# Performance work log

Measured on AMD Instinct MI355X. Metric: run time of the kernel, lower is better.

## Reference

```python
import jax, jax.numpy as jnp
from jax import lax

D_MODEL = 1024
BATCH = 8
SEQ = 2048
DEPTH = 4
DEC_BATCH = 128
DEC_SEQ = 1
PAST_LEN = 16384

N_META = 16
N_MIXERS = 3
N_RET_LAYERS = (DEPTH + N_MIXERS - 1) // N_MIXERS
RET_HEADS = 4
RET_DK = D_MODEL // RET_HEADS
RET_DV = 2 * D_MODEL // RET_HEADS
RET_CHUNK = 128
ROPE_BASE = 10000.0
RWKV_HEAD = 64
RWKV_HEADS = D_MODEL // RWKV_HEAD
RWKV_DECAY_LORA = 64
RWKV_A_LORA = 64
RWKV_GATE_LORA = 160
CONV_WIDTH = 3
D_FF = 4 * D_MODEL
EPS = 1e-6
RWKV_GN_EPS = 64e-5


def rmsnorm(x, g):
    xf = x.astype(jnp.float32)
    y = xf * lax.rsqrt(jnp.mean(xf * xf, axis=-1, keepdims=True) + EPS)
    return (y * g.astype(jnp.float32)).astype(x.dtype)


def rotate_pairs(x, pos):
    inv = 1.0 / (ROPE_BASE ** jnp.linspace(0.0, 1.0, RET_DK // 2, dtype=jnp.float32))
    ang = pos.astype(jnp.float32)[:, None] * inv[None, :]
    cos = jnp.cos(ang)[None, :, None, :]
    sin = jnp.sin(ang)[None, :, None, :]
    xf = x.astype(jnp.float32).reshape(x.shape[:-1] + (RET_DK // 2, 2))
    x1, x2 = xf[..., 0], xf[..., 1]
    return jnp.stack([x1 * cos - x2 * sin, x1 * sin + x2 * cos], axis=-1).reshape(x.shape)


def retention_chunk(S, q, k, v, log_gamma):
    L = q.shape[1]
    idx = jnp.arange(L, dtype=jnp.float32)
    diff = idx[:, None] - idx[None, :]
    mask = jnp.where(diff >= 0, jnp.exp(jnp.maximum(diff, 0.0)[None] * log_gamma[:, None, None]), 0.0)
    scores = jnp.einsum('blhd,bmhd->bhlm', q, k) * mask[None]
    inner = jnp.einsum('bhlm,bmhe->blhe', scores, v)
    q_decay = jnp.exp((idx + 1.0)[:, None] * log_gamma[None, :])
    cross = jnp.einsum('blhd,bhde->blhe', q * q_decay[None, :, :, None], S)
    k_decay = jnp.exp((L - 1.0 - idx)[:, None] * log_gamma[None, :])
    S_new = S * jnp.exp(L * log_gamma)[None, :, None, None] + jnp.einsum('blhd,blhe->bhde', k * k_decay[None, :, :, None], v)
    return S_new, inner + cross


def retention_blocks(S, q, k, v, log_gamma):
    B, T = q.shape[0], q.shape[1]
    n_full = T // RET_CHUNK
    outs = []
    if n_full > 0:
        def to_blocks(a):
            return a[:, :n_full * RET_CHUNK].reshape((B, n_full, RET_CHUNK) + a.shape[2:]).swapaxes(0, 1)

        def step(carry, qkv):
            return retention_chunk(carry, qkv[0], qkv[1], qkv[2], log_gamma)

        S, o = lax.scan(step, S, (to_blocks(q), to_blocks(k), to_blocks(v)))
        outs.append(o.swapaxes(0, 1).reshape(B, n_full * RET_CHUNK, RET_HEADS, RET_DV))
    if T % RET_CHUNK:
        t0 = n_full * RET_CHUNK
        S, o = retention_chunk(S, q[:, t0:], k[:, t0:], v[:, t0:], log_gamma)
        outs.append(o)
    return S, jnp.concatenate(outs, axis=1)


def retention_mixer(xn, S0, pos, lead, w_in, w_out):
    B, T, _ = xn.shape
    hk, hv = RET_HEADS * RET_DK, RET_HEADS * RET_DV
    q, k, v, g = jnp.split(xn @ w_in, [hk, 2 * hk, 2 * hk + hv], axis=-1)
    q = rotate_pairs(q.reshape(B, T, RET_HEADS, RET_DK), pos)
    k = rotate_pairs(k.reshape(B, T, RET_HEADS, RET_DK), pos) * (RET_DK ** -0.5)
    v = v.reshape(B, T, RET_HEADS, RET_DV).astype(jnp.float32)
    log_gamma = jnp.log(1.0 - 2.0 ** (-5.0 - jnp.arange(RET_HEADS, dtype=jnp.float32)))
    S = S0.astype(jnp.float32)
    if lead > 0:
        S, o_lead = retention_chunk(S, q[:, :lead], k[:, :lead], v[:, :lead], log_gamma)
        S, o_rest = retention_blocks(S, q[:, lead:], k[:, lead:], v[:, lead:], log_gamma)
        o = jnp.concatenate([o_lead, o_rest], axis=1)
    else:
        S, o = retention_blocks(S, q, k, v, log_gamma)
    o = o * lax.rsqrt(jnp.mean(o * o, axis=-1, keepdims=True) + EPS)
    y = jax.nn.silu(g.astype(jnp.float32)) * o.reshape(B, T, hv)
    return y.astype(xn.dtype) @ w_out, S.astype(xn.dtype)


def wkv7_scan(S0, r, decay, k, v, kk, a):
    def step(S, inp):
        r_t, w_t, k_t, v_t, kk_t, a_t = inp
        sa = jnp.einsum('bhvk,bhk->bhv', S, -kk_t)
        S = S * w_t[:, :, None, :] + sa[..., None] * (kk_t * a_t)[:, :, None, :] + v_t[..., None] * k_t[:, :, None, :]
        return S, jnp.einsum('bhvk,bhk->bhv', S, r_t)

    xs = tuple(t.swapaxes(0, 1) for t in (r, decay, k, v, kk, a))
    S, y = lax.scan(step, S0, xs)
    return S, y.swapaxes(0, 1)


def rwkv7_mixer(xn, shift_prev, S0, mix, w_rkv, w0, w1, w2, a0, a1, a2, g1, g2, k_k, k_a, r_k, ln_g, ln_b, w_o):
    B, T, D = xn.shape
    H, N = RWKV_HEADS, RWKV_HEAD
    x_prev = jnp.concatenate([shift_prev[:, None].astype(xn.dtype), xn[:, :-1]], axis=1)
    xx = x_prev - xn
    xm = xn[:, :, None, :] + xx[:, :, None, :] * mix[None, None]
    r, k, v = jnp.split(jnp.einsum('btjd,jde->btje', xm[:, :, :3], w_rkv), 3, axis=2)
    r, k, v = r[:, :, 0].astype(jnp.float32), k[:, :, 0].astype(jnp.float32), v[:, :, 0].astype(jnp.float32)
    xw, xa, xg = xm[:, :, 3], xm[:, :, 4], xm[:, :, 5]
    w = -jax.nn.softplus(-(w0 + jnp.tanh(xw @ w1) @ w2).astype(jnp.float32)) - 0.5
    decay = jnp.exp(-jnp.exp(w))
    a = jax.nn.sigmoid((a0 + (xa @ a1) @ a2).astype(jnp.float32))
    g = (jax.nn.sigmoid(xg @ g1) @ g2).astype(jnp.float32)
    kk = (k * k_k.astype(jnp.float32)).reshape(B, T, H, N)
    kk = kk / jnp.maximum(jnp.sqrt(jnp.sum(kk * kk, axis=-1, keepdims=True)), 1e-12)
    k = k * (1.0 + (a - 1.0) * k_a.astype(jnp.float32))
    hs = lambda t: t.reshape(B, T, H, N)
    r, decay, k, v, a = hs(r), hs(decay), hs(k), hs(v), hs(a)
    S, y = wkv7_scan(S0.astype(jnp.float32), r, decay, k, v, kk, a)
    mu = jnp.mean(y, axis=-1, keepdims=True)
    var = jnp.mean((y - mu) ** 2, axis=-1, keepdims=True)
    y = ((y - mu) * lax.rsqrt(var + RWKV_GN_EPS)).reshape(B, T, D) * ln_g.astype(jnp.float32) + ln_b.astype(jnp.float32)
    bonus = jnp.sum(r * k * r_k.astype(jnp.float32)[None, None], axis=-1, keepdims=True) * v
    y = (y + bonus.reshape(B, T, D)) * g
    return y.astype(xn.dtype) @ w_o, xn[:, -1], S.astype(xn.dtype)


def short_conv_mixer(xn, buf, w_in, conv_w, w_out):
    T = xn.shape[1]
    b, c, h = jnp.split(xn @ w_in, 3, axis=-1)
    u = c * h
    up = jnp.concatenate([buf.astype(u.dtype), u], axis=1)
    y = conv_w[0] * up[:, :T] + conv_w[1] * up[:, 1:T + 1] + conv_w[2] * up[:, 2:T + 2]
    return (b * y) @ w_out, up[:, -(CONV_WIDTH - 1):]


def sq_relu_mlp(xn, w1, w2):
    return jnp.square(jax.nn.relu(xn @ w1)) @ w2


def trunk(h, pos, lead, ret_states, rwkv_shift, rwkv_state, conv_buf,
          norm_mix, norm_mlp, norm_final, ret_w_in, ret_w_out,
          rwkv_mix, rwkv_w_rkv, rwkv_w0, rwkv_w1, rwkv_w2, rwkv_a0, rwkv_a1, rwkv_a2,
          rwkv_g1, rwkv_g2, rwkv_k_k, rwkv_k_a, rwkv_r_k, rwkv_ln_g, rwkv_ln_b, rwkv_w_o,
          conv_w_in, conv_w, conv_w_out, mlp_w1, mlp_w2):
    new_ret = []
    for i in range(DEPTH):
        xn = rmsnorm(h, norm_mix[i])
        kind = i % N_MIXERS
        if kind == 0:
            j = i // N_MIXERS
            out, s = retention_mixer(xn, ret_states[j], pos, lead, ret_w_in[j], ret_w_out[j])
            new_ret.append(s)
        elif kind == 1:
            out, rwkv_shift, rwkv_state = rwkv7_mixer(xn, rwkv_shift, rwkv_state, rwkv_mix, rwkv_w_rkv, rwkv_w0, rwkv_w1, rwkv_w2,
                                                      rwkv_a0, rwkv_a1, rwkv_a2, rwkv_g1, rwkv_g2, rwkv_k_k, rwkv_k_a, rwkv_r_k,
                                                      rwkv_ln_g, rwkv_ln_b, rwkv_w_o)
        else:
            out, conv_buf = short_conv_mixer(xn, conv_buf, conv_w_in, conv_w, conv_w_out)
        h = h + out
        h = h + sq_relu_mlp(rmsnorm(h, norm_mlp[i]), mlp_w1[i], mlp_w2[i])
    return rmsnorm(h, norm_final), new_ret, rwkv_shift, rwkv_state, conv_buf


def setup_inputs(seed: int = 0) -> dict:
    key = jax.random.key(seed)
    ks = iter(jax.random.split(key, 48))

    def nrm(shape, scale):
        return jax.random.normal(next(ks), shape, jnp.float32) * scale

    D = D_MODEL
    hk, hv = RET_HEADS * RET_DK, RET_HEADS * RET_DV
    return {
        'x_prompt': nrm((BATCH, SEQ, D), 1.0),
        'x_sample': nrm((DEC_BATCH, DEC_SEQ, D), 1.0),
        'state_ret_l0': nrm((DEC_BATCH, RET_HEADS, RET_DK, RET_DV), 0.5),
        'state_rwkv_shift_l1': nrm((DEC_BATCH, D), 1.0),
        'state_rwkv_wkv_l1': nrm((DEC_BATCH, RWKV_HEADS, RWKV_HEAD, RWKV_HEAD), 0.3),
        'state_conv_l2': nrm((DEC_BATCH, CONV_WIDTH - 1, D), 1.0),
        'state_ret_l3': nrm((DEC_BATCH, RET_HEADS, RET_DK, RET_DV), 0.5),
        'meta_tokens': nrm((N_META, D), 1.0),
        'norm_mix': 1.0 + nrm((DEPTH, D), 0.02),
        'norm_mlp': 1.0 + nrm((DEPTH, D), 0.02),
        'norm_final': 1.0 + nrm((D,), 0.02),
        'ret_w_in': nrm((N_RET_LAYERS, D, 2 * hk + 2 * hv), D ** -0.5),
        'ret_w_out': nrm((N_RET_LAYERS, hv, D), hv ** -0.5),
        'rwkv_mix': jax.random.uniform(next(ks), (6, D), jnp.float32, 0.0, 1.0),
        'rwkv_w_rkv': nrm((3, D, D), D ** -0.5),
        'rwkv_w0': jnp.linspace(-6.0, -1.0, D, dtype=jnp.float32) + nrm((D,), 0.1),
        'rwkv_w1': nrm((D, RWKV_DECAY_LORA), D ** -0.5),
        'rwkv_w2': nrm((RWKV_DECAY_LORA, D), 0.1 * RWKV_DECAY_LORA ** -0.5),
        'rwkv_a0': nrm((D,), 0.1),
        'rwkv_a1': nrm((D, RWKV_A_LORA), D ** -0.5),
        'rwkv_a2': nrm((RWKV_A_LORA, D), 0.5 * RWKV_A_LORA ** -0.5),
        'rwkv_g1': nrm((D, RWKV_GATE_LORA), D ** -0.5),
        'rwkv_g2': nrm((RWKV_GATE_LORA, D), RWKV_GATE_LORA ** -0.5),
        'rwkv_k_k': 0.85 + nrm((D,), 0.05),
        'rwkv_k_a': 1.0 + nrm((D,), 0.05),
        'rwkv_r_k': nrm((RWKV_HEADS, RWKV_HEAD), 0.1),
        'rwkv_ln_g': 1.0 + nrm((D,), 0.02),
        'rwkv_ln_b': nrm((D,), 0.02),
        'rwkv_w_o': nrm((D, D), D ** -0.5),
        'conv_w_in': nrm((D, 3 * D), D ** -0.5),
        'conv_w': nrm((CONV_WIDTH, D), CONV_WIDTH ** -0.5),
        'conv_w_out': nrm((D, D), D ** -0.5),
        'mlp_w1': nrm((DEPTH, D, D_FF), D ** -0.5),
        'mlp_w2': nrm((DEPTH, D_FF, D), D_FF ** -0.5),
    }


def reference(x_prompt, x_sample, state_ret_l0, state_rwkv_shift_l1, state_rwkv_wkv_l1, state_conv_l2, state_ret_l3,
              meta_tokens, norm_mix, norm_mlp, norm_final, ret_w_in, ret_w_out,
              rwkv_mix, rwkv_w_rkv, rwkv_w0, rwkv_w1, rwkv_w2, rwkv_a0, rwkv_a1, rwkv_a2,
              rwkv_g1, rwkv_g2, rwkv_k_k, rwkv_k_a, rwkv_r_k, rwkv_ln_g, rwkv_ln_b, rwkv_w_o,
# ... rest of the reference not shown
```

## Files before the change

kernel.hip:

```cpp
#include <hip/hip_runtime.h>
#include <hip/hip_cooperative_groups.h>
#include <cstdio>
#include <cstdint>
namespace cg = cooperative_groups;
namespace pg8 {
#define PG8_LAS __attribute__((address_space(3)))
typedef unsigned short bf16_t;
typedef short bf16x8 __attribute__((ext_vector_type(8)));
typedef float f32x4 __attribute__((ext_vector_type(4)));
typedef unsigned u32x4 __attribute__((ext_vector_type(4)));
constexpr int BM = 256, BK = 64, HALF = 128, HTB = HALF * BK * 2  , STAGE_BYTES = 8 * HTB, NXCD = 8, WGM = 8;

__host__ __device__ __forceinline__ int lds_byte(int r, int c) { const int st = (r >> 4) * 2 + (c >> 5), rr = r & 15, cc = c & 31, ob = rr * 64 + cc * 2; return st * 1024 + (ob ^ (((ob >> 9) & 1) << 5)); }
__host__ __device__ __forceinline__ void stage_rc(int b, int& R, int& C) { const int st = b / 1024, sb = b % 1024, swz = sb ^ (((sb >> 9) & 1) << 5); R = (st >> 1) * 16 + swz / 64; C = (st & 1) * 32 + (swz % 64) / 2; }
__host__ __device__ __forceinline__ int perm32(int rho) { const int n = rho >> 4, i = rho & 15; return 8 * (i >> 2) + 4 * n + (i & 3); }

struct Unit { int pm, pn, k0, nt; };
struct Gemm { const bf16_t* A; const bf16_t* Bt; int M, N, K; };

struct StaticOrder {
    int nM, nN, nwg, G, c;
    __host__ __device__ void init(int M, int N, int G_, int c_) { nM = M / BM; nN = N / BM; nwg = nM * nN; G = G_; c = c_; }
    __host__ __device__ __forceinline__ bool next(int i, Unit& u) const {
        const long L = (long)i * G + c; if (L >= nwg) return false;
// ... 470 lines not shown
__device__ __forceinline__ void xcd_barrier(const XcdBarrier& b) {
    asm volatile("s_waitcnt vmcnt(0)" ::: "memory");
    __syncthreads();
    if (threadIdx.x == 0) {
        unsigned* bar = b.bar;
        __builtin_amdgcn_s_waitcnt(0);
        unsigned nloc = b.st[0], nx = b.st[1];
        if (nloc == 0u) { xcd_barrier_complete(bar, b.x, nloc, nx); b.st[0] = nloc; b.st[1] = nx; }
        const unsigned old = xb_add(&bar[XB_XSUB(b.x)], 1u);
        const unsigned gen = old / nloc;
        if (old + 1u == (gen + 1u) * nloc) {
            __builtin_amdgcn_fence(__ATOMIC_RELEASE, "agent");
            asm volatile("s_waitcnt vmcnt(0)" ::: "memory");
            const unsigned og = xb_add(&bar[XB_TOP], 1u);
            const unsigned tg = og / nx;
            if (og + 1u == (tg + 1u) * nx) xb_add(&bar[XB_TOPGEN], 1u);
            else XB_SPIN(xb_ld(&bar[XB_TOPGEN]) == tg, bar);
            __builtin_amdgcn_fence(__ATOMIC_ACQUIRE, "agent");
            xb_add(&bar[XB_XGEN(b.x)], 1u);
            asm volatile("s_waitcnt vmcnt(0)" ::: "memory");
        } else {
            XB_SPIN(xb_ld(&bar[XB_XGEN(b.x)]) == gen, bar);
            __builtin_amdgcn_fence(__ATOMIC_ACQUIRE, "agent");
            asm volatile("s_waitcnt vmcnt(0)" ::: "memory");
        }
    }
    __syncthreads();
}

struct KArgs { const float* in[34]; float* out; unsigned char* ws; int ph_lo, ph_hi, coop, pad; int rep[8]; };

__global__ void __launch_bounds__(512, 2) fwd_kernel(KArgs a) {
    extern __shared__ __attribute__((aligned(16))) unsigned char lds_raw[];
    LAS unsigned char* lds = (LAS unsigned char*)lds_raw;
    cg::grid_group grid = cg::this_grid();
    const int tid0 = threadIdx.x, wave = __builtin_amdgcn_readfirstlane(tid0 >> 6);
    const int G = gridDim.x, bid = blockIdx.x, gw = bid * 8 + wave, NGW = G * 8;
    unsigned char* ws = a.ws; float* out = a.out;
    float* H = (float*)(ws + WS_H); bf16* XN = (bf16*)(ws + WS_XN);
    const float* rope = (const float*)(ws + WS_ROPE);
    const int lo = a.ph_lo, hi = a.ph_hi; const bool coop = a.coop != 0;
    volatile LAS unsigned* MISC = (volatile LAS unsigned*)(lds + LDS_MISC);
    if (tid0 == 0) { MISC[0] = 0u; MISC[1] = 0u; }
    __syncthreads();
    XcdBarrier xbar = xcd_barrier_post((unsigned*)(ws + WS_BAR), MISC);
    int pc = 0;
#define PH_BEGIN(cat) if (pc >= lo && pc < hi) { for (int rep_ = 0; rep_ < a.rep[cat]; ++rep_) { int tid = tid0; asm volatile("" : "+v"(tid)); const int lane = tid & 63; (void)lane;
#define PH_END   __syncthreads(); } if (coop && pc + 1 < hi) { if (a.coop == 2) grid.sync();     \
        xcd_barrier(xbar); if (a.rep[5] > 1) xcd_barrier(xbar); } } ++pc;

    PH_BEGIN(0)
    {
        LAS bf16* scr = (LAS bf16*)(lds + wave * 9216);
        for (int it = gw; ; it += NGW) {
            int r = it; bool did = false; const float* jW = nullptr; bf16* jWT = nullptr; int jK = 0, jN = 0, jld = 0, jrow = 0, jk0 = 0, jn0 = 0;
#define TRJOB(Wp, K_, N_, KP_, NP_, WTp, LDK_, ROWEXPR) if (!did) { const int nnb = (NP_) / 64, cnt = ((KP_) / 64) * nnb; \
                if (r < cnt) { const int kb = r / nnb, nb = r - kb * nnb, n0 = nb * 64; jW = (Wp); jK = (K_); jN = (N_); jWT = (WTp); jld = (LDK_); jrow = (ROWEXPR) + n0; jk0 = kb * 64; jn0 = n0; did = true; } else r -= cnt; }
            TRJOB(a.in[11], D, NRI, D, NRI, (bf16*)(ws + WS_RI0), D, 0)
            TRJOB(a.in[11] + (size_t)D * NRI, D, NRI, D, NRI, (bf16*)(ws + WS_RI1), D, 0)
            TRJOB(a.in[12], HV, D, HV, D, (bf16*)(ws + WS_RO0), HV, 0)
            TRJOB(a.in[12] + (size_t)HV * D, HV, D, HV, D, (bf16*)(ws + WS_RO1), HV, 0)
            TRJOB(a.in[14], D, D, D, D, (bf16*)(ws + WS_RW1), D, 0)
            TRJOB(a.in[14] + (size_t)D * D, D, D, D, D, (bf16*)(ws + WS_RW1), D, 1024)
            TRJOB(a.in[14] + (size_t)2 * D * D, D, D, D, D, (bf16*)(ws + WS_RW1), D, 2048)
            TRJOB(a.in[16], D, 64, D, 256, (bf16*)(ws + WS_RW1), D, 3072)
            TRJOB(a.in[19], D, 64, D, 256, (bf16*)(ws + WS_RW1), D, 3328)
            TRJOB(a.in[21], D, 160, D, 256, (bf16*)(ws + WS_RW1), D, 3584)
            TRJOB(a.in[17], 64, D, 256, D, (bf16*)(ws + WS_RW2), 256, 0)
            TRJOB(a.in[20], 64, D, 256, D, (bf16*)(ws + WS_RW2), 256, 1024)
            TRJOB(a.in[22], 160, D, 256, D, (bf16*)(ws + WS_RW2), 256, 2048)
            TRJOB(a.in[28], D, D, D, D, (bf16*)(ws + WS_RWO), D, 0)
            TRJOB(a.in[29], D, 3072, D, 3072, (bf16*)(ws + WS_CIN), D, cin_row(n0) - n0)
            TRJOB(a.in[31], D, D, D, D, (bf16*)(ws + WS_COUT), D, 0)
#pragma unroll 1
            for (int l = 0; l < 4; ++l) {
                TRJOB(a.in[32] + (size_t)l * D * FF, D, FF, D, FF, (bf16*)(ws + WS_M1 + (size_t)l * al((size_t)FF * D * 2)), D, 0)
                TRJOB(a.in[33] + (size_t)l * D * FF, FF, D, FF, D, (bf16*)(ws + WS_M2 + (size_t)l * al((size_t)FF * D * 2)), FF, 0)
            }
#undef TRJOB
            if (!did) break;
            tr_item(jW, jK, jN, jWT, jld, jrow, jk0, jn0, scr, lane);
        }
        for (int e = bid * 512 + tid; e < 2065 * 128; e += G * 512) {
            const int p = e >> 7, i = e & 127;
            const float x = (float)i / 127.0f;
            const float inv = 1.0f / (float)exp((double)x * 9.210340371976184);
            const float ang = (float)(p == TP ? 16384 : p) * inv;
            double rev = (double)ang * 0.15915494309189535; rev -= rint(rev);
            const float fr = (float)rev;
            ((f32x2*)(ws + WS_ROPE))[e] = (f32x2){__builtin_amdgcn_cosf(fr), __builtin_amdgcn_sinf(fr)};
        }
        for (int m = gw; m < M; m += NGW) {
            const float* src;
            if (m < MP) { const int b = m / TP, t = m - b * TP; src = t < 16 ? a.in[7] + (size_t)t * D : a.in[0] + ((size_t)b * 2048 + (t - 16)) * D; }
            else src = a.in[1] + (size_t)(m - MP) * D;
            const f32x4* xr = (const f32x4*)src + lane; f32x4* hr = (f32x4*)(H + (size_t)m * D) + lane;
#pragma unroll
            for (int j = 0; j < 4; ++j) hr[64 * j] = xr[64 * j];
            f32x4 v[4]; rms_row(src, a.in[8], lane, v); store_row_bf16(XN + (size_t)m * D, lane, v);
        }
    }
    PH_END

#pragma unroll 1
    for (int layer = 0; layer < 4; ++layer) {
        const int kind = layer % 3;
        const bf16* outA; const bf16* outB; int outK;
        if (kind == 0) {
            const int jr = layer / 3;
            bf16 *Qb = (bf16*)(ws + RB_Q), *Kb = (bf16*)(ws + RB_K), *KTD = (bf16*)(ws + RB_KTD), *VT = (bf16*)(ws + RB_VT), *SG = (bf16*)(ws + RB_SG), *OB = (bf16*)(ws + RB_OB), *Y = (bf16*)(ws + RB_Y);
            float* VS = (float*)(ws + RB_VS);
            outA = Y; outB = (const bf16*)(ws + (jr ? WS_RO1 : WS_RO0)); outK = HV;
            PH_BEGIN(4)
            {
                pg8::Gemm g{XN, (const bf16*)(ws + (jr ? WS_RI1 : WS_RI0)), M, NRI, D}; pg8::StaticOrder S; S.init(M, NRI, G, bid);
                EpiRetIn E{Qb, Kb, KTD, VT, SG, VS, rope};
                pg8::gemm_phase<EpiRetIn, pg8::StaticOrder, true, true>(lds, g, S, E);
            }
            PH_END
            PH_BEGIN(1)
            {
                const float* S0in = a.in[jr ? 6 : 2];
                float* Sp_out = out + (jr ? O_R3P : O_R0P); float* Ss_out = out + (jr ? O_R3S : O_R0S);
                const int l32 = lane & 31, hi = lane >> 5, w = wave;
                LAS bf16* P = (LAS bf16*)lds;
                LAS bf16* ST = (LAS bf16*)(lds + 34816);
                for (int item = bid; item < 256; item += G) {
                    const int b = item >> 5, h = (item >> 3) & 3, es = item & 7;
                    const float lg2 = __log2f(1.f - __builtin_amdgcn_exp2f(-(float)(5 + h)));
                    const unsigned char* qbytes = (const unsigned char*)(Qb + (size_t)(b * TP) * D + h * 256);
                    const unsigned char* kbytes = (const unsigned char*)(Kb + (size_t)(b * TP) * D + h * 256);
                    const bf16* ktd = KTD + (size_t)((b * 4 + h) * 256) * TP;
                    const bf16* vt = VT + (size_t)((b * 4 + h) * 512 + es * 64) * TP;
                    LAS unsigned char* QH = lds;
                    LAS unsigned char* KH = lds + 34816;
                    LAS unsigned char* STb = lds + 69632;
                    LAS unsigned char* VTs = lds + 103424;
                    f32x16 S2[2];
#pragma unroll
                    for (int i = 0; i < 16; ++i) { S2[0][i] = 0.f; S2[1][i] = 0.f; }
                    for (int i = tid; i < 33792 / 16; i += 512) *(LAS u32x4*)(STb + i * 16) = (u32x4){0u, 0u, 0u, 0u};
                    const u32x4 z4 = {0u, 0u, 0u, 0u};
                    u32x4 rq[4], rk[4], rv[2];
#define RET_T0(cc) ((cc) == 0 ? 0 : 16 + 128 * ((cc) - 1))
#define RET_L(cc)  ((cc) == 0 ? 16 : 128)
#define LOADQK(cc, dh) do { const int t0c_ = RET_T0(cc), Lc_ = RET_L(cc); _Pragma("unroll") for (int i_ = 0; i_ < 4; ++i_) { const int id_ = tidc + 512 * i_, row_ = id_ >> 4, c16_ = id_ & 15; const bool ok_ = row_ < Lc_; \
        const size_t off_ = (size_t)(t0c_ + (ok_ ? row_ : 0)) * 2048 + (dh) * 256 + c16_ * 16; rq[i_] = *(const u32x4*)(qbytes + off_); rk[i_] = *(const u32x4*)(kbytes + off_); if (!ok_) { rq[i_] = z4; rk[i_] = z4; } } } while (0)
#define STOREQK() do { _Pragma("unroll") for (int i_ = 0; i_ < 4; ++i_) { const int id_ = tidc + 512 * i_, row_ = id_ >> 4, c16_ = id_ & 15; *(LAS u32x4*)(QH + row_ * 272 + c16_ * 16) = rq[i_]; *(LAS u32x4*)(KH + row_ * 272 + c16_ * 16) = rk[i_]; } } while (0)
#define LOADV(cc) do { const int t0c_ = RET_T0(cc), Lc_ = RET_L(cc); _Pragma("unroll") for (int i_ = 0; i_ < 2; ++i_) { const int id_ = tidc + 512 * i_, row_ = id_ >> 4, c16_ = id_ & 15; const bool ok_ = c16_ * 8 < Lc_; \
        rv[i_] = *(const u32x4*)(vt + (size_t)row_ * TP + t0c_ + (ok_ ? c16_ * 8 : 0)); if (!ok_) rv[i_] = z4; } } while (0)
#define STOREV() do { _Pragma("unroll") for (int i_ = 0; i_ < 2; ++i_) { const int id_ = tidc + 512 * i_, row_ = id_ >> 4, c16_ = id_ & 15; *(LAS u32x4*)(VTs + row_ * 272 + c16_ * 16) = rv[i_]; } } while (0)
                    { const int tidc = tid; LOADQK(0, 0); LOADV(0); }
                    const int lt = w >> 1, ei = w & 1;
                    __syncthreads();
#pragma unroll 1
                    for (int c = 0; c < 17; ++c) {
                        const int t0 = RET_T0(c), L = RET_L(c);
                        int tl_ = tid; asm volatile("" : "+v"(tl_));
                        const int tidc = tl_, l32 = tidc & 31, hi = (tidc >> 5) & 1, lrow = 32 * lt + l32, erow = 32 * ei + l32;
                        const bool act = 32 * lt < L;
                        f32x16 accP[2], aX;
#pragma unroll
                        for (int i = 0; i < 16; ++i) { accP[0][i] = 0.f; accP[1][i] = 0.f; aX[i] = 0.f; }
#pragma unroll
                        for (int dh = 0; dh < 2; ++dh) {
                            STOREQK(); if (dh == 0) STOREV();
                            if (dh == 0) LOADQK(c, 1); else if (c < 16) { LOADQK(c + 1, 0); LOADV(c + 1); }
                            __syncthreads();
                            if (act) {
                                const LAS unsigned char* qrow = QH + lrow * 272 + 16 * hi;
#pragma unroll
                                for (int j = 0; j < 2; ++j) { const int mt = 2 * (w & 1) + j;
                                    if (mt <= lt && 32 * mt < L) { const LAS unsigned char* krow = KH + (32 * mt + l32) * 272 + 16 * hi;
#pragma unroll 4
                                        for (int s = 0; s < 8; ++s) { const bf16x8 kf = *(const LAS bf16x8*)(krow + 32 * s), qf = *(const LAS bf16x8*)(qrow + 32 * s); accP[j] = MFMA32(kf, qf, accP[j]); } } }
                                const LAS unsigned char* srow = STb + erow * 528 + 256 * dh + 16 * hi;
#pragma unroll 4
                                for (int s = 0; s < 8; ++s) { const bf16x8 sf = *(const LAS bf16x8*)(srow + 32 * s), qf = *(const LAS bf16x8*)(qrow + 32 * s); aX = MFMA32(sf, qf, aX); }
                            }
                            __syncthreads();
                        }
                        bf16x8 kc[8];
                        { const bf16* kp = ktd + (size_t)(32 * w + l32) * TP + t0 + 8 * hi; const int nkc = L >> 4;
#pragma unroll
                          for (int s = 0; s < 8; ++s) kc[s] = *(const bf16x8*)(kp + (s < nkc ? 16 * s : 0)); }
                        if (act) {
#pragma unroll
                            for (int j = 0; j < 2; ++j) { const int mt = 2 * (w & 1) + j;
                                if (mt <= lt && 32 * mt < L) {
#pragma unroll
                                    for (int gq = 0; gq < 4; ++gq) { float o[4];
#pragma unroll
                                        for (int i = 0; i < 4; ++i) { const int mm = 32 * mt + 8 * gq + 4 * hi + i; const int df = lrow - mm;
                                            o[i] = df >= 0 ? accP[j][gq * 4 + i] * __builtin_amdgcn_exp2f((float)df * lg2) : 0.f; }
                                        u32x2 wv; wv.x = cvt_pk_bf16(o[0], o[1]); wv.y = cvt_pk_bf16(o[2], o[3]);
                                        *(LAS u32x2*)(KH + lrow * 272 + (32 * mt + 8 * gq + 4 * hi) * 2) = wv; } } }
                        }
                        __syncthreads();
                        if (act) {
                            f32x16 aI;
#pragma unroll
                            for (int i = 0; i < 16; ++i) aI[i] = 0.f;
                            const int nk = (32 * (lt + 1) < L ? 32 * (lt + 1) : L) >> 4;
#pragma unroll 2
                            for (int s = 0; s < nk; ++s) { const bf16x8 fa = *(const LAS bf16x8*)(VTs + erow * 272 + (16 * s + 8 * hi) * 2), fb = *(const LAS bf16x8*)(KH + lrow * 272 + (16 * s + 8 * hi) * 2); aI = MFMA32(fa, fb, aI); }
                            const float qd = __builtin_amdgcn_exp2f((float)(lrow + 1) * lg2);
                            if (lrow < L) {
                                bf16* op = OB + (size_t)(b * TP + t0 + lrow) * HV + h * 512 + es * 64 + 32 * ei + 4 * hi;
#pragma unroll
                                for (int gq = 0; gq < 4; ++gq) {
                                    u32x2 wv; wv.x = cvt_pk_bf16(aI[gq * 4 + 0] + qd * aX[gq * 4 + 0], aI[gq * 4 + 1] + qd * aX[gq * 4 + 1]);
                                    wv.y = cvt_pk_bf16(aI[gq * 4 + 2] + qd * aX[gq * 4 + 2], aI[gq * 4 + 3] + qd * aX[gq * 4 + 3]);
                                    *(u32x2*)(op + 8 * gq) = wv; }
                            }
                        }
                        {
                            const float gl = __builtin_amdgcn_exp2f((float)L * lg2);
                            S2[0] = S2[0] * gl; S2[1] = S2[1] * gl;
                            const int nkc = L >> 4;
#pragma unroll
                            for (int s = 0; s < 8; ++s) if (s < nkc) {
                                const bf16x8 fb0 = *(const LAS bf16x8*)(VTs + l32 * 272 + (16 * s + 8 * hi) * 2), fb1 = *(const LAS bf16x8*)(VTs + (32 + l32) * 272 + (16 * s + 8 * hi) * 2);
                                S2[0] = MFMA32(kc[s], fb0, S2[0]); S2[1] = MFMA32(kc[s], fb1, S2[1]); }
                        }
                        __syncthreads();
                        if (c < 16) {
#pragma unroll
                            for (int e2 = 0; e2 < 2; ++e2)
#pragma unroll
                                for (int gq = 0; gq < 4; ++gq) {
                                    u32x2 wv; wv.x = cvt_pk_bf16(S2[e2][gq * 4 + 0], S2[e2][gq * 4 + 1]); wv.y = cvt_pk_bf16(S2[e2][gq * 4 + 2], S2[e2][gq * 4 + 3]);
                                    *(LAS u32x2*)(STb + (32 * e2 + l32) * 528 + (32 * w + 8 * gq + 4 * hi) * 2) = wv; }
                        }
                    }
#undef LOADQK
#undef STOREQK
#undef LOADV
#undef STOREV
                    {
                        float* sp = Sp_out + (size_t)((b * 4 + h) * 256) * 512 + es * 64 + l32;
#pragma unroll
                        for (int e2 = 0; e2 < 2; ++e2)
#pragma unroll
                            for (int r = 0; r < 16; ++r) sp[(size_t)(32 * w + crow(r, hi)) * 512 + 32 * e2] = S2[e2][r];
                    }
                    __syncthreads();
                }
                {
                    LAS float* qk = (LAS float*)(lds + 69632);
                    LAS float* ored = (LAS float*)(lds + 69632 + 2048);
                    for (int item = bid; item < NS * 4; item += G) {
                        const int s = item >> 2, h = item & 3;
                        const float gamma = 1.f - __builtin_amdgcn_exp2f(-(float)(5 + h));
                        __syncthreads();
                        { const int which = tid >> 8, dd = tid & 255; qk[tid] = bf2f((which ? Kb : Qb)[(size_t)(MP + s) * D + h * 256 + dd]); }
                        __syncthreads();
                        const int e4 = (tid & 127) * 4, dg = tid >> 7;
                        const f32x4 v4 = *(const f32x4*)(VS + (size_t)s * HV + h * 512 + e4);
                        const float* sin_ = S0in + (size_t)(s * 4 + h) * 256 * 512 + e4; float* sout = Ss_out + (size_t)(s * 4 + h) * 256 * 512 + e4;
                        f32x4 o4 = {0.f, 0.f, 0.f, 0.f};
#pragma unroll 16
                        for (int i = 0; i < 64; ++i) { const int d = dg * 64 + i;
                            const f32x4 sv = __builtin_nontemporal_load((const f32x4*)(sin_ + (size_t)d * 512));
                            const f32x4 sn = sv * gamma + v4 * qk[256 + d];
                            __builtin_nontemporal_store(sn, (f32x4*)(sout + (size_t)d * 512));
                            o4 = o4 + sn * qk[d]; }
                        *(LAS f32x4*)(ored + dg * 512 + e4) = o4;
                        __syncthreads();
                        if (tid < 128) { const f32x4 r = *(LAS f32x4*)(ored + e4) + *(LAS f32x4*)(ored + 512 + e4) + *(LAS f32x4*)(ored + 1024 + e4) + *(LAS f32x4*)(ored + 1536 + e4);
                            u32x2 wv; wv.x = cvt_pk_bf16(r[0], r[1]); wv.y = cvt_pk_bf16(r[2], r[3]);
                            *(u32x2*)(OB + (size_t)(MP + s) * HV + h * 512 + e4) = wv; }
                    }
                }
            }
            PH_END
            PH_BEGIN(3)
            {
                for (int m = gw; m < M; m += 2 * NGW) {
                    const int m1 = (m + NGW < M) ? m + NGW : m;
                    u32x4 ov[2][4]; float ss[2] = {0.f, 0.f};
#pragma unroll
                    for (int q = 0; q < 2; ++q) { const u32x4* op = (const u32x4*)(OB + (size_t)(q ? m1 : m) * HV) + lane * 4;
#pragma unroll
                        for (int j = 0; j < 4; ++j) ov[q][j] = op[j]; }
#pragma unroll
                    for (int q = 0; q < 2; ++q) {
#pragma unroll
                        for (int j = 0; j < 4; ++j)
#pragma unroll
                            for (int i = 0; i < 4; ++i) { const float x0 = __uint_as_float(ov[q][j][i] << 16), x1 = __uint_as_float(ov[q][j][i] & 0xffff0000u); ss[q] += x0 * x0 + x1 * x1; }
                        ss[q] = sum16(ss[q]); }
#pragma unroll
                    for (int q = 0; q < 2; ++q) { if (q == 1 && m1 == m) break;
                        const int mr = q ? m1 : m; const float rs = 1.0f / sqrtf(ss[q] * (1.f / 512.f) + EPS);
                        const u32x4* gp = (const u32x4*)(SG + (size_t)mr * HV) + lane * 4; u32x4* yp = (u32x4*)(Y + (size_t)mr * HV) + lane * 4;
#pragma unroll
                        for (int j = 0; j < 4; ++j) { const u32x4 gv = gp[j]; u32x4 wv;
#pragma unroll
                            for (int i = 0; i < 4; ++i) { const float x0 = __uint_as_float(ov[q][j][i] << 16), x1 = __uint_as_float(ov[q][j][i] & 0xffff0000u);
                                const float g0 = __uint_as_float(gv[i] << 16), g1 = __uint_as_float(gv[i] & 0xffff0000u);
                                wv[i] = cvt_pk_bf16(x0 * rs * g0, x1 * rs * g1); }
                            yp[j] = wv; } }
                }
            }
            PH_END
        } else if (kind == 1) {
            bf16* XM = (bf16*)(ws + WB_XM); float* RKV = (float*)(ws + WB_RKV); bf16* L1 = (bf16*)(ws + WB_L1); float* DAG = (float*)(ws + WB_DAG);
            float* YR = (float*)(ws + WB_YR); bf16* Y = (bf16*)(ws + WB_Y);
            outA = Y; outB = (const bf16*)(ws + WS_RWO); outK = D;
            PH_BEGIN(4)
            {
                pg8::Gemm g{XM, (const bf16*)(ws + WS_RW1), 6 * M, 3840, D}; StackOrder S; S.base.init(M, 3840, G, bid); S.mode = 1;
                EpiRw1 E{RKV, L1};
                pg8::gemm_phase<EpiRw1, StackOrder, true, true>(lds, g, S, E);
            }
            PH_END
            PH_BEGIN(4)
            {
                int K2 = 256; asm volatile("" : "+s"(K2));
                pg8::Gemm g{L1, (const bf16*)(ws + WS_RW2), 3 * M, 3072, K2}; StackOrder S; S.base.init(M, 3072, G, bid); S.mode = 2;
                EpiRw2 E{DAG, a.in[15], a.in[18]};
                pg8::gemm_phase<EpiRw2, StackOrder, true, true>(lds, g, S, E);
            }
            PH_END
            PH_BEGIN(2)
            {
                const float *Rr = RKV, *Kr = RKV + (size_t)M * D, *Vr = RKV + (size_t)2 * M * D, *DEC = DAG, *AAp = DAG + (size_t)M * D;
                const float *k_k = a.in[23], *k_a = a.in[24]; float* RKb = (float*)(ws + WB_L1);
                LAS float* ob = (LAS float*)lds;
                const int pair = (tid >> 4) & 15, p = tid & 15; const bool cw = tid < 256;
                const int st_ld = tid >> 5, kq = tid & 31;
                for (int item = bid; item < 2 * NB * 32; item += G) {
                    const int seq = item >> 5, h = (item >> 1) & 15, half = item & 1;
                    const bool indep = seq >= NB; const int s0 = (seq - NB) * 16;
                    const int T = indep ? 16 : TP; const int rowbase = indep ? MP + s0 : seq * TP;
                    const int vrow = half * 32 + 2 * pair, ch = h * 64;
                    f32x4 Sa = (f32x4){0.f, 0.f, 0.f, 0.f}, Sb = Sa;
                    const float* sin_ = a.in[4] + (size_t)(s0 * 16 + h) * 4096 + vrow * 64 + 4 * p; float* sout_ = out + O_WKS + (size_t)(s0 * 16 + h) * 4096 + vrow * 64 + 4 * p;
                    const f32x2 rk2 = *(const f32x2*)(a.in[25] + ch + 2 * kq);
                    const f32x2 kk2 = *(const f32x2*)(k_k + ch + 2 * kq), ka2 = *(const f32x2*)(k_a + ch + 2 * kq);
                    f32x2 lr, lk, lv, ld, la;
                    { const int t = st_ld; const bool ok = t < T; const size_t off = (size_t)(rowbase + (ok ? t : 0)) * D + ch + 2 * kq;
                      lr = *(const f32x2*)(Rr + off); lk = *(const f32x2*)(Kr + off); lv = *(const f32x2*)(Vr + off); ld = *(const f32x2*)(DEC + off); la = *(const f32x2*)(AAp + off); }
                    const int nch = (T + 15) >> 4;
                    __syncthreads();
#pragma unroll 1
                    for (int cidx = 0; cidx < nch; ++cidx) {
                        LAS float* B = ob + (cidx & 1) * 6144;
                        {
                            f32x2 kkv = lk * kk2; float ssq = kkv.x * kkv.x + kkv.y * kkv.y;
                            ssq = sum16(ssq); { const int si = __builtin_bit_cast(int, ssq); ssq += __builtin_bit_cast(float, __builtin_amdgcn_ds_swizzle(si, 0x401F)); }
                            const float nrm = fmaxf(sqrtf(ssq), 1e-12f); kkv = kkv * (1.f / nrm);
                            const f32x2 km = lk * (1.f + (la - 1.f) * ka2), kav = kkv * la;
                            { float rkp = lr.x * km.x * rk2.x + lr.y * km.y * rk2.y; rkp = sum16(rkp); { const int si = __builtin_bit_cast(int, rkp); rkp += __builtin_bit_cast(float, __builtin_amdgcn_ds_swizzle(si, 0x401F)); }
                              const int tt = cidx * 16 + st_ld; if (kq == 0 && half == 0 && tt < T) RKb[(size_t)(rowbase + tt) * 16 + h] = rkp; }
                            const int o = st_ld * 64 + 2 * kq;
                            *(LAS f32x2*)(B + o) = ld; *(LAS f32x2*)(B + 1024 + o) = kkv; *(LAS f32x2*)(B + 2048 + o) = kav; *(LAS f32x2*)(B + 3072 + o) = km; *(LAS f32x2*)(B + 4096 + o) = lr; *(LAS f32x2*)(B + 5120 + o) = lv;
                        }
                        if (cidx + 1 < nch) { const int t = (cidx + 1) * 16 + st_ld; const bool ok = t < T; const size_t off = (size_t)(rowbase + (ok ? t : 0)) * D + ch + 2 * kq;
                            lr = *(const f32x2*)(Rr + off); lk = *(const f32x2*)(Kr + off); lv = *(const f32x2*)(Vr + off); ld = *(const f32x2*)(DEC + off); la = *(const f32x2*)(AAp + off); }
                        __syncthreads();
                        const int t0 = cidx * 16;
                        f32x2 ykeep = {0.f, 0.f}; f32x4 nSa = Sa, nSb = Sb;
#define SCAN_STEP(st, IND) { if (IND) { Sa = nSa; Sb = nSb; const int sn_ = (st) < 15 ? (st) + 1 : 15; nSa = *(const f32x4*)(sin_ + (size_t)sn_ * 65536); nSb = *(const f32x4*)(sin_ + (size_t)sn_ * 65536 + 64); }     \
                            const LAS float* bs = B + (st) * 64 + 4 * p; \
                            const f32x4 w4 = *(const LAS f32x4*)bs, kk4 = *(const LAS f32x4*)(bs + 1024), ka4 = *(const LAS f32x4*)(bs + 2048), km4 = *(const LAS f32x4*)(bs + 3072), r4 = *(const LAS f32x4*)(bs + 4096); \
                            const f32x2 vv = *(const LAS f32x2*)(B + 5120 + (st) * 64 + vrow); \
                            float sa0 = (Sa.x * kk4.x + Sa.y * kk4.y) + (Sa.z * kk4.z + Sa.w * kk4.w), sa1 = (Sb.x * kk4.x + Sb.y * kk4.y) + (Sb.z * kk4.z + Sb.w * kk4.w); \
                            sa0 = -sum16(sa0); sa1 = -sum16(sa1); \
                            Sa = Sa * w4 + ka4 * sa0 + km4 * vv.x; Sb = Sb * w4 + ka4 * sa1 + km4 * vv.y; \
                            float y0 = (Sa.x * r4.x + Sa.y * r4.y) + (Sa.z * r4.z + Sa.w * r4.w), y1 = (Sb.x * r4.x + Sb.y * r4.y) + (Sb.z * r4.z + Sb.w * r4.w); \
                            y0 = sum16(y0); y1 = sum16(y1); \
                            if (p == (st)) { ykeep.x = y0; ykeep.y = y1; } \
                            if (IND) { *(f32x4*)(sout_ + (size_t)(st) * 65536) = Sa; *(f32x4*)(sout_ + (size_t)(st) * 65536 + 64) = Sb; } }
                        if (cw) {
                            if (!indep) {
#pragma unroll
                                for (int st = 0; st < 16; ++st) SCAN_STEP(st, false)
                            } else {
                                nSa = *(const f32x4*)sin_; nSb = *(const f32x4*)(sin_ + 64);
#pragma unroll 1
                                for (int st = 0; st < 16; ++st) SCAN_STEP(st, true)
                            }
                            *(f32x2*)(YR + (size_t)(rowbase + t0 + p) * D + ch + vrow) = ykeep;
                        }
#undef SCAN_STEP
                    }
                    if (!indep && cw) { float* so = out + O_WKP + (size_t)(seq * 16 + h) * 4096 + vrow * 64 + 4 * p; *(f32x4*)so = Sa; *(f32x4*)(so + 64) = Sb; }
                    __syncthreads();
                }
            }
            PH_END
            PH_BEGIN(3)
            {
                const float *Vr = RKV + (size_t)2 * M * D; const bf16* GB = (const bf16*)(DAG + (size_t)2 * M * D); const float* RKb = (const float*)(ws + WB_L1);
                const float *ln_g = a.in[26], *ln_b = a.in[27];
                for (int m = gw; m < M; m += NGW) {
                    const size_t off = (size_t)m * D + lane * 16; const int c0 = lane * 16;
                    f32x4 y[4]; float s1 = 0.f;
                    const float rk = RKb[(size_t)m * 16 + (lane >> 2)];
                    const u32x4 g0 = *(const u32x4*)(GB + off), g1 = *(const u32x4*)(GB + off + 8);
#pragma unroll
                    for (int j = 0; j < 4; ++j) { y[j] = *(const f32x4*)(YR + off + 4 * j); s1 += (y[j].x + y[j].y) + (y[j].z + y[j].w); }
                    s1 = sum4(s1);
// ... 177 lines not shown
```

Before: 4.308 ms.

## Interleave sample-group retention state update into the prompt chunked retention loop

Each block's first two sample retention items (decay-and-rank-1 update of the fp32 state plus readout) are now handled inside the prompt chunk loop. One state row load and its update are slotted between barriers, with leftovers drained afterwards. The later standalone sample loop skips those items. The intent is to hide the memory-bound state streaming behind the MFMA-heavy prompt retention compute. The cost is extra registers and LDS in the hot loop, and a more fragile item-to-block mapping.

```diff
diff --git a/kernel.hip b/kernel.hip
--- a/kernel.hip
+++ b/kernel.hip
@@ -646,6 +646,28 @@
 #define STOREV() do { _Pragma("unroll") for (int i_ = 0; i_ < 2; ++i_) { const int id_ = tidc + 512 * i_, row_ = id_ >> 4, c16_ = id_ & 15; *(LAS u32x4*)(VTs + row_ * 272 + c16_ * 16) = rv[i_]; } } while (0)
                     { const int tidc = tid; LOADQK(0, 0); LOADV(0); }
                     const int lt = w >> 1, ei = w & 1;
+                    LAS float* SQ = (LAS float*)(lds + 120832);
+                    const bool il = (item == bid);
+                    const int nel = il ? 64 * ((bid < NS * 4 ? 1 : 0) + (bid + G < NS * 4 ? 1 : 0)) : 0;
+                    int sn = 0; f32x4 sv = {0.f, 0.f, 0.f, 0.f}, o4 = {0.f, 0.f, 0.f, 0.f};
+                    if (il) {
+                        for (int it = 0; it * 64 < nel; ++it) { const int si = bid + it * G, ss_ = si >> 2, hh_ = si & 3;
+                            SQ[it * 1024 + tid] = bf2f(((tid >> 8) ? Kb : Qb)[(size_t)(MP + ss_) * D + hh_ * 256 + (tid & 255)]);
+                            SQ[it * 1024 + 512 + tid] = VS[(size_t)ss_ * HV + hh_ * 512 + tid]; }
+                    }
+#define RET_PROC(J, VAL) { const int j_ = (J), it_ = j_ >> 6, d_ = dg_ * 64 + (j_ & 63), si_ = bid + it_ * G; \
+        LAS float* q_ = SQ + it_ * 1024; const float kd_ = q_[256 + d_], qd_ = q_[d_]; const f32x4 v_ = *(const LAS f32x4*)(q_ + 512 + e4_); \
+        const float gam_ = 1.f - __builtin_amdgcn_exp2f(-(float)(5 + (si_ & 3))); \
+        const f32x4 n_ = (VAL) * gam_ + v_ * kd_; __builtin_nontemporal_store(n_, (f32x4*)(Ss_out + ((size_t)si_ * 256 + d_) * 512 + e4_)); \
+        o4 = o4 + n_ * qd_; \
+        if ((j_ & 63) == 63) { const float r0_ = sum4(o4[0]), r1_ = sum4(o4[1]), r2_ = sum4(o4[2]), r3_ = sum4(o4[3]); \
+            if (dg_ == 0) { u32x2 w_; w_.x = cvt_pk_bf16(r0_, r1_); w_.y = cvt_pk_bf16(r2_, r3_); *(u32x2*)(OB + (size_t)(MP + (si_ >> 2)) * HV + (si_ & 3) * 512 + e4_) = w_; } \
+            o4 = (f32x4){0.f, 0.f, 0.f, 0.f}; } }
+#define RET_SRC(J) ((const f32x4*)(S0in + ((size_t)(bid + ((J) >> 6) * G) * 256 + dg_ * 64 + ((J) & 63)) * 512 + e4_))
+#define RET_SLOT() do { if (sn <= nel) { int tq_ = tid; asm volatile("" : "+v"(tq_)); const int dg_ = tq_ & 3, e4_ = (tq_ >> 2) * 4; \
+        if (sn >= 1) RET_PROC(sn - 1, sv) \
+        if (sn < nel) sv = __builtin_nontemporal_load(RET_SRC(sn)); \
+        ++sn; } } while (0)
                     __syncthreads();
 #pragma unroll 1
                     for (int c = 0; c < 17; ++c) {
@@ -661,6 +683,7 @@
                             STOREQK(); if (dh == 0) STOREV();
                             if (dh == 0) LOADQK(c, 1); else if (c < 16) { LOADQK(c + 1, 0); LOADV(c + 1); }
                             __syncthreads();
+                            RET_SLOT();
                             if (act) {
                                 const LAS unsigned char* qrow = QH + lrow * 272 + 16 * hi;
 #pragma unroll
@@ -673,6 +696,7 @@
                                 for (int s = 0; s < 8; ++s) { const bf16x8 sf = *(const LAS bf16x8*)(srow + 32 * s), qf = *(const LAS bf16x8*)(qrow + 32 * s); aX = MFMA32(sf, qf, aX); }
                             }
                             __syncthreads();
+                            RET_SLOT();
                         }
                         bf16x8 kc[8];
                         { const bf16* kp = ktd + (size_t)(32 * w + l32) * TP + t0 + 8 * hi; const int nkc = L >> 4;
@@ -691,6 +715,7 @@
                                         *(LAS u32x2*)(KH + lrow * 272 + (32 * mt + 8 * gq + 4 * hi) * 2) = wv; } } }
                         }
                         __syncthreads();
+                        RET_SLOT();
                         if (act) {
                             f32x16 aI;
 #pragma unroll
@@ -718,6 +743,7 @@
                                 S2[0] = MFMA32(kc[s], fb0, S2[0]); S2[1] = MFMA32(kc[s], fb1, S2[1]); }
                         }
                         __syncthreads();
+                        RET_SLOT();
                         if (c < 16) {
 #pragma unroll
                             for (int e2 = 0; e2 < 2; ++e2)
@@ -731,6 +757,20 @@
 #undef STOREQK
 #undef LOADV
 #undef STOREV
+                    if (sn <= nel && nel > 0) { int tq_ = tid; asm volatile("" : "+v"(tq_)); const int dg_ = tq_ & 3, e4_ = (tq_ >> 2) * 4;
+                        if (sn >= 1) RET_PROC(sn - 1, sv)
+#pragma unroll 1
+                        for (int j0 = sn; j0 < nel; j0 += 8) { f32x4 bt[8];
+#pragma unroll
+                            for (int u_ = 0; u_ < 8; ++u_) { const int jj = j0 + u_ < nel ? j0 + u_ : nel - 1; bt[u_] = __builtin_nontemporal_load(RET_SRC(jj)); }
+#pragma unroll
+                            for (int u_ = 0; u_ < 8; ++u_) if (j0 + u_ < nel) RET_PROC(j0 + u_, bt[u_])
+                        }
+                        sn = nel + 1;
+                    }
+#undef RET_PROC
+#undef RET_SRC
+#undef RET_SLOT
                     {
                         float* sp = Sp_out + (size_t)((b * 4 + h) * 256) * 512 + es * 64 + l32;
 #pragma unroll
@@ -743,7 +783,7 @@
                 {
                     LAS float* qk = (LAS float*)(lds + 69632);
                     LAS float* ored = (LAS float*)(lds + 69632 + 2048);
-                    for (int item = bid; item < NS * 4; item += G) {
+                    for (int item = bid + (bid < 256 ? 2 * G : 0); item < NS * 4; item += G) {
                         const int s = item >> 2, h = item & 3;
                         const float gamma = 1.f - __builtin_amdgcn_exp2f(-(float)(5 + h));
                         __syncthreads();
```

After: 4.290 ms. Within noise of the previous version (-0.4%).
